# Kernel tuning notes

Measured on AMD Instinct MI355X. Metric: run time of the kernel, lower is better.

The kernel has to match this reference:

```python
"""Two interleaved layers of a conditioned hybrid decoder trunk.

Layer i uses token mixer (i mod 2): 0 = HGRN2 gated linear recurrence with state
expansion (chunkwise), 1 = chunked causal gMLP spatial gating. Every layer is wrapped
by a macaron pair of half-step SwiGLU FFNs. Each of the three sub-layers uses sandwich
RMSNorm (pre and post) and adaLN shift / scale / gate from a per-sequence vector c.

Inputs: x (BATCH, SEQ, D_MODEL) float32, c (BATCH, D_MODEL) float32, plus weights.
Output: (BATCH, SEQ, D_MODEL).
"""
import functools
import jax, jax.numpy as jnp
from jax import lax


D_MODEL = 1024
BATCH = 2
SEQ = 16384
DEPTH = 2

N_MIXERS = 2
N_SUB = 3
EPS = 1e-6

HG_KDIM = 128
HG_HEADS = D_MODEL // HG_KDIM
HG_VDIM = D_MODEL // HG_HEADS
HG_F = HG_HEADS * HG_KDIM
HG_CHUNK = 64

GM_FFN = 6 * D_MODEL
GM_HALF = GM_FFN // 2
GM_GROUPS = 8
GM_GDIM = GM_HALF // GM_GROUPS
GM_CHUNK = 128

D_FF = ((8 * D_MODEL // 3 + 127) // 128) * 128

N_HGRN = (DEPTH + 1) // 2
N_GMLP = DEPTH // 2


def rms_norm(h, g):
    hf = h.astype(jnp.float32)
    y = hf * lax.rsqrt(jnp.mean(hf * hf, axis=-1, keepdims=True) + EPS)
    return (y * g.astype(jnp.float32)).astype(h.dtype)


def layer_norm(h, g, b):
    hf = h.astype(jnp.float32)
    mu = jnp.mean(hf, axis=-1, keepdims=True)
    d = hf - mu
    y = d * lax.rsqrt(jnp.mean(d * d, axis=-1, keepdims=True) + EPS)
    return (y * g.astype(jnp.float32) + b.astype(jnp.float32)).astype(h.dtype)


def swiglu(h, w_in, w_out):
    a, b = jnp.split(h @ w_in, 2, axis=-1)
    return (jax.nn.silu(a) * b) @ w_out


def hgrn2_mix(h, w_in, w_out, out_norm, lb):
    """HGRN2: f = lb + (1-lb) sigmoid(W_f x), k = 1 - f, S_t = diag(f_t) S_{t-1} + k_t i_t^T,
    o_t = S_t^T q_t, per-head RMSNorm, output gate silu(g). Chunkwise over HG_CHUNK."""
    B, S, _ = h.shape
    f32 = jnp.float32
    proj = h @ w_in
    q, f, i, g = jnp.split(proj, [HG_F, 2 * HG_F, 2 * HG_F + D_MODEL], axis=-1)
    q = jax.nn.silu(q.astype(f32))
    fx = f.astype(f32)
    log_f = jnp.logaddexp(jnp.log(lb), jnp.log1p(-lb) + jax.nn.log_sigmoid(fx))
    k = (1.0 - lb) * jax.nn.sigmoid(-fx)
    nc = S // HG_CHUNK

    def to_chunks(t, d):
        return t.reshape(B, nc, HG_CHUNK, HG_HEADS, d).transpose(1, 0, 3, 2, 4)

    qc = to_chunks(q, HG_KDIM)
    kc = to_chunks(k, HG_KDIM)
    vc = to_chunks(i.astype(f32), HG_VDIM)
    bc = jnp.cumsum(to_chunks(log_f, HG_KDIM), axis=3)
    causal = jnp.tril(jnp.ones((HG_CHUNK, HG_CHUNK), bool))[:, :, None]

    def step(state, inp):
        qb, kb, vb, bb = inp
        o_inter = jnp.einsum('bhtk,bhkv->bhtv', qb * jnp.exp(bb), state)
        diff = bb[:, :, :, None, :] - bb[:, :, None, :, :]
        decay = jnp.exp(jnp.where(causal, diff, -jnp.inf))
        scores = jnp.einsum('bhtk,bhtsk,bhsk->bhts', qb, decay, kb)
        o_intra = jnp.einsum('bhts,bhsv->bhtv', scores, vb)
        b_last = bb[:, :, -1:, :]
        k_dec = kb * jnp.exp(b_last - bb)
        new_state = state * jnp.exp(b_last[:, :, 0, :, None]) + jnp.einsum('bhsk,bhsv->bhkv', k_dec, vb)
        return new_state, o_inter + o_intra

    state0 = jnp.zeros((B, HG_HEADS, HG_KDIM, HG_VDIM), f32)
    _, o = lax.scan(step, state0, (qc, kc, vc, bc))
    o = o.transpose(1, 0, 3, 2, 4).reshape(B, S, HG_HEADS, HG_VDIM)
    gate = jax.nn.silu(g.astype(f32)).reshape(B, S, HG_HEADS, HG_VDIM)
    o = rms_norm(o, out_norm) * gate
    return o.reshape(B, S, D_MODEL).astype(h.dtype) @ w_out


def gmlp_mix(h, w_in, b_in, ln_g, ln_b, w_s, b_s, w_out):
    """Chunked causal gMLP: z = gelu(x W + b), [u, v] = z, v = LN(v),
    out = u * (W_s v + b_s) with W_s lower-triangular per channel group within 128-chunks."""
    B, S, _ = h.shape
    z = jax.nn.gelu(h @ w_in + b_in)
    u, v = jnp.split(z, 2, axis=-1)
    v = layer_norm(v, ln_g, ln_b)
    nc = S // GM_CHUNK
    vc = v.reshape(B, nc, GM_CHUNK, GM_GROUPS, GM_GDIM)
    ws = w_s * jnp.tril(jnp.ones((GM_CHUNK, GM_CHUNK), w_s.dtype))[None]
    vm = jnp.einsum('gts,bnsgc->bntgc', ws, vc) + b_s.T[None, None, :, :, None]
    return (u * vm.reshape(B, S, GM_HALF)) @ w_out


def sublayer(x, fn, pre_g, post_g, shift, scale, gate, res_w):
    h = rms_norm(x, pre_g) * (1.0 + scale) + shift
    return x + res_w * gate * rms_norm(fn(h), post_g)


def setup_inputs(seed: int = 0) -> dict:
    key = jax.random.key(seed)
    ks = jax.random.split(key, 24)
    f32 = jnp.float32

    def nrm(k, shape, s):
        return s * jax.random.normal(k, shape, f32)

    return {
        "x": nrm(ks[0], (BATCH, SEQ, D_MODEL), 1.0),
        "c": nrm(ks[1], (BATCH, D_MODEL), 1.0),
        "ada_w": nrm(ks[2], (DEPTH, D_MODEL, 3 * N_SUB * D_MODEL), 0.5 * D_MODEL ** -0.5),
        "ada_b": nrm(ks[3], (DEPTH, 3 * N_SUB * D_MODEL), 0.02),
        "norm_pre": 1.0 + nrm(ks[4], (DEPTH, N_SUB, D_MODEL), 0.02),
        "norm_post": 1.0 + nrm(ks[5], (DEPTH, N_SUB, D_MODEL), 0.02),
        "ffn_w_in": nrm(ks[6], (DEPTH, 2, D_MODEL, 2 * D_FF), D_MODEL ** -0.5),
        "ffn_w_out": nrm(ks[7], (DEPTH, 2, D_FF, D_MODEL), D_FF ** -0.5),
        "hg_w_in": nrm(ks[8], (N_HGRN, D_MODEL, 2 * HG_F + 2 * D_MODEL), D_MODEL ** -0.5),
        "hg_w_out": nrm(ks[9], (N_HGRN, D_MODEL, D_MODEL), D_MODEL ** -0.5),
        "hg_out_norm": 1.0 + nrm(ks[10], (N_HGRN, HG_VDIM), 0.02),
        "hg_lb": nrm(ks[11], (DEPTH + 1, HG_F), 0.1),
        "gm_w_in": nrm(ks[12], (N_GMLP, D_MODEL, GM_FFN), D_MODEL ** -0.5),
        "gm_b_in": nrm(ks[13], (N_GMLP, GM_FFN), 0.02),
        "gm_ln_g": 1.0 + nrm(ks[14], (N_GMLP, GM_HALF), 0.02),
        "gm_ln_b": nrm(ks[15], (N_GMLP, GM_HALF), 0.02),
        "gm_w_s": nrm(ks[16], (N_GMLP, GM_GROUPS, GM_CHUNK, GM_CHUNK), GM_CHUNK ** -0.5),
        "gm_b_s": 1.0 + nrm(ks[17], (N_GMLP, GM_GROUPS, GM_CHUNK), 0.02),
        "gm_w_out": nrm(ks[18], (N_GMLP, GM_HALF, D_MODEL), GM_HALF ** -0.5),
    }


def reference(x, c, ada_w, ada_b, norm_pre, norm_post, ffn_w_in, ffn_w_out,
              hg_w_in, hg_w_out, hg_out_norm, hg_lb,
              gm_w_in, gm_b_in, gm_ln_g, gm_ln_b, gm_w_s, gm_b_s, gm_w_out):
    B = x.shape[0]
    lb_all = jnp.cumsum(jax.nn.softmax(hg_lb.astype(jnp.float32), axis=0), axis=0)
    cond = jax.nn.silu(c)
    for i in range(DEPTH):
        mod = (cond @ ada_w[i] + ada_b[i]).reshape(B, 3 * N_SUB, D_MODEL)[:, :, None, :]
        j = i // N_MIXERS
        if i % N_MIXERS == 0:
            mixer = functools.partial(hgrn2_mix, w_in=hg_w_in[j], w_out=hg_w_out[j],
                                      out_norm=hg_out_norm[j], lb=lb_all[i])
        else:
            mixer = functools.partial(gmlp_mix, w_in=gm_w_in[j], b_in=gm_b_in[j], ln_g=gm_ln_g[j],
                                      ln_b=gm_ln_b[j], w_s=gm_w_s[j], b_s=gm_b_s[j], w_out=gm_w_out[j])
        fns = (functools.partial(swiglu, w_in=ffn_w_in[i, 0], w_out=ffn_w_out[i, 0]),
               mixer,
               functools.partial(swiglu, w_in=ffn_w_in[i, 1], w_out=ffn_w_out[i, 1]))
        res_ws = (0.5, 1.0, 0.5)
        for s in range(N_SUB):
            x = sublayer(x, fns[s], norm_pre[i, s], norm_post[i, s],
                         mod[:, 3 * s], mod[:, 3 * s + 1], mod[:, 3 * s + 2], res_ws[s])
    return x
```

## Files before the change

kernel.hip:

```cpp
#include <hip/hip_runtime.h>
#include <hip/hip_cooperative_groups.h>
#include <cstdio>
#include <cstdint>
namespace cg = cooperative_groups;
__device__ __forceinline__ int TID() { int t = threadIdx.x; asm volatile("" : "+v"(t)); return t; }
__device__ __forceinline__ int BID() { int b = blockIdx.x; asm volatile("" : "+s"(b)); return b; }
#ifndef GEMM_WGM
#define GEMM_WGM 8
#endif
namespace pg8 {
#define PG8_LAS __attribute__((address_space(3)))
typedef unsigned short bf16_t;
typedef short bf16x8 __attribute__((ext_vector_type(8)));
typedef float f32x4 __attribute__((ext_vector_type(4)));
typedef unsigned u32x4 __attribute__((ext_vector_type(4)));
constexpr int BM = 256, BK = 64, HALF = 128, HTB = HALF * BK * 2  , STAGE_BYTES = 8 * HTB, NXCD = 8, WGM = GEMM_WGM;

__host__ __device__ __forceinline__ int lds_byte(int r, int c) { const int st = (r >> 4) * 2 + (c >> 5), rr = r & 15, cc = c & 31, ob = rr * 64 + cc * 2; return st * 1024 + (ob ^ (((ob >> 9) & 1) << 5)); }
__host__ __device__ __forceinline__ void stage_rc(int b, int& R, int& C) { const int st = b / 1024, sb = b % 1024, swz = sb ^ (((sb >> 9) & 1) << 5); R = (st >> 1) * 16 + swz / 64; C = (st & 1) * 32 + (swz % 64) / 2; }
__host__ __device__ __forceinline__ int perm32(int rho) { const int n = rho >> 4, i = rho & 15; return 8 * (i >> 2) + 4 * n + (i & 3); }

struct Unit { int pm, pn; };
struct Gemm { const bf16_t* A; const bf16_t* Bt; int M, N, K; };

// ... 234 lines not shown

__device__ __forceinline__ float frcp(float x) { return __builtin_amdgcn_rcpf(x); }
__device__ __forceinline__ float fexp(float x) { return __builtin_amdgcn_exp2f(x * 1.4426950408889634f); }
__device__ __forceinline__ float flog(float x) { return __builtin_amdgcn_logf(x) * 0.6931471805599453f; }
__device__ __forceinline__ float silu_f(float x) { return x * frcp(1.f + fexp(-x)); }
__device__ __forceinline__ float gelu_f(float x) { const float u = 1.5957691216f * (x + 0.044715f * x * x * x); return x * frcp(1.f + fexp(-u)); }
__device__ __forceinline__ f32x4 sigmoid4(const f32x4 x) {
    f32x4 r;
#pragma unroll
    for (int j = 0; j < 4; ++j) r[j] = __builtin_amdgcn_rcpf(1.f + __builtin_amdgcn_exp2f(x[j] * -1.4426950408889634f));
    return r;
}
__device__ __forceinline__ f32x4 silu4(const f32x4 x) { return x * sigmoid4(x); }
__device__ __forceinline__ f32x4 gelu4(const f32x4 x) { const f32x4 u = (x + x * x * x * 0.044715f) * 1.5957691216f; return x * sigmoid4(u); }
typedef _Float16 f16x2 __attribute__((ext_vector_type(2)));
__device__ __forceinline__ unsigned pk_h2(float a, float b) { f16x2 v; v.x = (_Float16)a; v.y = (_Float16)b; return __builtin_bit_cast(unsigned, v); }
__device__ __forceinline__ float h_lo(unsigned w) { return (float)__builtin_bit_cast(f16x2, w).x; }
__device__ __forceinline__ float h_hi(unsigned w) { return (float)__builtin_bit_cast(f16x2, w).y; }
__device__ __forceinline__ float bf_lo(unsigned w) { return __uint_as_float(w << 16); }
__device__ __forceinline__ float bf_hi(unsigned w) { return __uint_as_float(w & 0xffff0000u); }
__device__ __forceinline__ float bf1(unsigned short h) { return __uint_as_float(((unsigned)h) << 16); }
__device__ __forceinline__ u32x4 pack8(const f32x4 a, const f32x4 b) { u32x4 w; w.x = cvt_pk_bf16(a[0], a[1]); w.y = cvt_pk_bf16(a[2], a[3]); w.z = cvt_pk_bf16(b[0], b[1]); w.w = cvt_pk_bf16(b[2], b[3]); return w; }
#define DPP_ADD(v_, ctrl_, rm_) v_ += __builtin_bit_cast(float, __builtin_amdgcn_update_dpp(0, __builtin_bit_cast(int, v_), ctrl_, rm_, 0xF, false))
__device__ __forceinline__ float wave_sum(float v) {
    DPP_ADD(v, 0xB1, 0xF);
    DPP_ADD(v, 0x4E, 0xF);
    DPP_ADD(v, 0x141, 0xF);
    DPP_ADD(v, 0x140, 0xF);
    DPP_ADD(v, 0x142, 0xA);
    DPP_ADD(v, 0x143, 0xC);
    return __builtin_bit_cast(float, __builtin_amdgcn_readlane(__builtin_bit_cast(int, v), 63));
}
#define LDS_WAIT() asm volatile("s_waitcnt lgkmcnt(0)" ::: "memory")
#define LDS_BARRIER() do { asm volatile("s_waitcnt lgkmcnt(0)" ::: "memory"); __builtin_amdgcn_s_barrier(); asm volatile("" ::: "memory"); } while (0)

struct Epi {
    static constexpr bool PERM = true, AFTER_DRAIN = false;
    int mode_in;
    __device__ __forceinline__ void operator()(const f32x4 (&acc)[2][2][4][2], const pg8::Unit& u_in, int wr, int wc, int fr, int fq) const {
        if (mode_in == 7) return;
        const CAS Params* kp = KP();
        unsigned char* ws = kp->ws;
        pg8::Unit u = u_in; const int mode = mode_in & 7;
        if (mode_in & 8) { u.pm = 0; u.pn = u_in.pn & 3; }
        const int row0 = u.pm * 256 + wr * 64 + fr;
        if (mode == 0) {
            bf16_t* o0 = (bf16_t*)(ws + OFF_YH); constexpr int ldc = D;
            const int col0 = u.pn * 256 + wc * 32 + 8 * fq;
#pragma unroll
            for (int ai = 0; ai < 2; ++ai)
#pragma unroll
                for (int m = 0; m < 4; ++m) { bf16_t* rowp = o0 + (size_t)(row0 + ai * 128 + m * 16) * ldc + col0;
#pragma unroll
                    for (int bj = 0; bj < 2; ++bj) *(u32x4*)(rowp + bj * 128) = pack8(acc[ai][bj][m][0], acc[ai][bj][m][1]); }
        } else if (mode == 1) {
            bf16_t* o0 = (bf16_t*)(ws + OFF_R1); constexpr int ldc = DFF;
            const int col0 = u.pn * 128 + wc * 32 + 8 * fq;
#pragma unroll
            for (int ai = 0; ai < 2; ++ai)
#pragma unroll
                for (int m = 0; m < 4; ++m) { bf16_t* rowp = o0 + (size_t)(row0 + ai * 128 + m * 16) * ldc + col0;
                    const f32x4 r0 = silu4(acc[ai][0][m][0]) * acc[ai][1][m][0], r1 = silu4(acc[ai][0][m][1]) * acc[ai][1][m][1];
                    *(u32x4*)rowp = pack8(r0, r1); }
        } else if (mode == 2) {
            bf16_t* o0 = (bf16_t*)(ws + OFF_R1); bf16_t* o1 = (bf16_t*)(ws + OFF_R1 + 64 * MiB); bf16_t* o2 = (bf16_t*)(ws + OFF_R1 + 128 * MiB); bf16_t* o3 = (bf16_t*)(ws + OFF_R2 + 128 * MiB);
            bf16_t* f0 = (bf16_t*)(ws + OFF_R2); const float* p0 = kp->in[11];
            const int sect = u.pn >> 2;
            const int col0 = (u.pn & 3) * 256 + wc * 32 + 8 * fq;
            if (sect == 1) {
#pragma unroll
                for (int bj = 0; bj < 2; ++bj) {
                    const int c = col0 + bj * 128;
                    f32x4 lbv[2], omv[2];
#pragma unroll
                    for (int n = 0; n < 2; ++n) {
                        const f32x4 a0 = *(const f32x4*)(p0 + c + 4 * n), a1 = *(const f32x4*)(p0 + 1024 + c + 4 * n), a2 = *(const f32x4*)(p0 + 2048 + c + 4 * n);
#pragma unroll
                        for (int j = 0; j < 4; ++j) { const float mx = fmaxf(a0[j], fmaxf(a1[j], a2[j])); const float e0 = fexp(a0[j] - mx), e1 = fexp(a1[j] - mx), e2 = fexp(a2[j] - mx);
                            const float lb = e0 / (e0 + e1 + e2); lbv[n][j] = lb; omv[n][j] = 1.f - lb; }
                    }
#pragma unroll
                    for (int ai = 0; ai < 2; ++ai)
#pragma unroll
                        for (int m = 0; m < 4; ++m) { const size_t off = (size_t)(row0 + ai * 128 + m * 16) * 1024 + c;
                            f32x4 l0, l1;
                            const f32x4 g0 = sigmoid4(acc[ai][bj][m][0]), g1 = sigmoid4(acc[ai][bj][m][1]);
#pragma unroll
                            for (int j = 0; j < 4; ++j) { l0[j] = flog(lbv[0][j] + omv[0][j] * g0[j]); l1[j] = flog(lbv[1][j] + omv[1][j] * g1[j]); }
                            { u32x4 lw; lw.x = pk_h2(l0[0], l0[1]); lw.y = pk_h2(l0[2], l0[3]); lw.z = pk_h2(l1[0], l1[1]); lw.w = pk_h2(l1[2], l1[3]); *(u32x4*)(f0 + off) = lw; }
                            }
                }
            } else {
                bf16_t* dst = sect == 0 ? o0 : (sect == 2 ? o2 : o3);
                const bool act = sect != 2;
#pragma unroll
                for (int ai = 0; ai < 2; ++ai)
#pragma unroll
                    for (int m = 0; m < 4; ++m) { bf16_t* rowp = dst + (size_t)(row0 + ai * 128 + m * 16) * 1024 + col0;
#pragma unroll
                        for (int bj = 0; bj < 2; ++bj) { f32x4 v0 = acc[ai][bj][m][0], v1 = acc[ai][bj][m][1];
                            if (act) { v0 = silu4(v0); v1 = silu4(v1); }
                            *(u32x4*)(rowp + bj * 128) = pack8(v0, v1); } }
            }
        } else if (mode == 3) {
            bf16_t* o0 = (bf16_t*)(ws + OFF_R1); constexpr int ldc = 3072; const float* p0 = kp->in[13];
            const int col0 = u.pn * 256 + wc * 32 + 8 * fq;
            f32x4 bv[2][2];
#pragma unroll
            for (int bj = 0; bj < 2; ++bj)
#pragma unroll
                for (int n = 0; n < 2; ++n) bv[bj][n] = *(const f32x4*)(p0 + col0 + bj * 128 + 4 * n);
            u32x4 qc[2], qn[2];
            qc[0] = *(const u32x4*)(o0 + (size_t)row0 * ldc + col0); qc[1] = *(const u32x4*)(o0 + (size_t)row0 * ldc + col0 + 128); qn[0] = qc[0]; qn[1] = qc[1];
#pragma unroll
            for (int ai = 0; ai < 2; ++ai)
#pragma unroll
// ... 60 lines not shown
    else { r -= nC; src = L == 0 ? kp->in[9] : kp->in[18]; K = L == 0 ? D : 3072; N = D; dst = L == 0 ? Wb + W_HGOUT : Wb + W_GMOUT; }
    const int nblk = N >> 5, kb = r / nblk, nb = r - kb * nblk;
    const int dstrow0 = nb * 32, k0 = kb * 64;
    const int srccol0 = swz ? (((dstrow0 & 128) ? DFF : 0) + (dstrow0 >> 8) * 128 + (dstrow0 & 127)) : dstrow0;
    sp = src + (size_t)(k0 + (lane >> 5)) * N + srccol0 + (lane & 31);
    dp = dst + (size_t)(dstrow0 + (lane >> 3)) * K + k0 + 8 * (lane & 7);
}
__device__ __forceinline__ void tp_finish(const float (&R)[32], bf16_t* dp, int K, LAS float* scr, int lane) {
#pragma unroll
    for (int i = 0; i < 32; ++i) scr[(2 * i + (lane >> 5)) * 33 + (lane & 31)] = R[i];
    LDS_WAIT(); asm volatile("" ::: "memory");
    const int c = lane & 7;
    float tv[4][8];
#pragma unroll
    for (int j = 0; j < 4; ++j) { const LAS float* s = scr + (8 * c) * 33 + (lane >> 3) + 8 * j;
#pragma unroll
        for (int e8 = 0; e8 < 8; ++e8) tv[j][e8] = s[e8 * 33]; }
#pragma unroll
    for (int j = 0; j < 4; ++j) {
        u32x4 o; o.x = cvt_pk_bf16(tv[j][0], tv[j][1]); o.y = cvt_pk_bf16(tv[j][2], tv[j][3]); o.z = cvt_pk_bf16(tv[j][4], tv[j][5]); o.w = cvt_pk_bf16(tv[j][6], tv[j][7]);
        *(u32x4*)(dp + (size_t)(8 * j) * K) = o; }
    LDS_WAIT(); asm volatile("" ::: "memory");
}
__device__ __forceinline__ void prep_weights(LAS unsigned char* lds, int L) {
    const CAS Params* kp = KP();
    const int lane = TID() & 63, wave = TID() >> 6;
    LAS float* scr = (LAS float*)(lds + wave * 8448);
    bf16_t* Wb = (bf16_t*)(kp->ws + OFF_W);
    const int gw = BID() * 8 + wave, NGW = gridDim.x * 8;
    const int total = 2 * 2816 + 2 * 1408 + (L == 0 ? 2048 + 512 : 3072 + 1536);
    for (int it = gw; it < total; it += 2 * NGW) {
        const bool hasB = it + NGW < total;
        const float *spA, *spB; bf16_t *dpA, *dpB; int NA, NB, KA, KB;
        tp_params(kp, L, Wb, it, lane, spA, NA, dpA, KA);
        tp_params(kp, L, Wb, hasB ? it + NGW : it, lane, spB, NB, dpB, KB);
        float RA[32], RB[32];
#pragma unroll
        for (int i = 0; i < 32; ++i) RA[i] = spA[(size_t)(2 * i) * NA];
#pragma unroll
        for (int i = 0; i < 32; ++i) RB[i] = hasB ? spB[(size_t)(2 * i) * NB] : 0.f;
        tp_finish(RA, dpA, KA, scr, lane);
        if (hasB) tp_finish(RB, dpB, KB, scr, lane);
    }
}
__device__ __forceinline__ void mod_gemv(LAS unsigned char* lds) {
    const CAS Params* kp = KP(); const float* cin = kp->in[1]; const float* adaw = kp->in[2]; const float* adab = kp->in[3];
    const int tid = TID(), lane = tid & 63, wave = tid >> 6;
    LAS float* cond = (LAS float*)(lds + 73728);
    LAS float* red = (LAS float*)(lds + 73728 + 8192);
    float* mod = (float*)(kp->ws + OFF_MOD);
    __syncthreads();
    for (int i = tid; i < 2048; i += 512) cond[i] = silu_f(cin[i]);
    __syncthreads();
    for (int it = BID(); it < 144; it += gridDim.x) {
        const int l = it / 72, n = (it - l * 72) * 128 + 2 * lane;
        const float* w = adaw + (size_t)l * D * 9216 + n;
        const int k0 = wave * 128;
        f32x2v a0 = (f32x2v){0.f, 0.f}, a1 = a0;
#pragma unroll 32
        for (int k = 0; k < 128; ++k) { const f32x2v wv = *(const f32x2v*)(w + (size_t)(k0 + k) * 9216); a0 += wv * cond[k0 + k]; a1 += wv * cond[1024 + k0 + k]; }
        *(LAS f32x2v*)(red + (wave * 2 + 0) * 128 + 2 * lane) = a0; *(LAS f32x2v*)(red + (wave * 2 + 1) * 128 + 2 * lane) = a1;
        __syncthreads();
        if (tid < 256) { const int b = tid >> 7, ln = tid & 127; float sacc = 0.f;
#pragma unroll
            for (int w8 = 0; w8 < 8; ++w8) sacc += red[(w8 * 2 + b) * 128 + ln];
            const int n2 = (it - l * 72) * 128 + ln;
            mod[(size_t)(l * 2 + b) * 9216 + n2] = sacc + adab[l * 9216 + n2]; }
        __syncthreads();
    }
}

#ifndef XBF16
#define XBF16 1
#endif
__device__ __forceinline__ void norm_phase(int upd_l, int upd_s, int h_l, int h_s, int xsrc, int xdst, bool dummy, int vc) {
    const CAS Params* kp = KP(); unsigned char* ws = kp->ws; const float* npre = kp->in[4]; const float* npost = kp->in[5];
    const unsigned char* xin = xsrc == 0 ? (const unsigned char*)kp->in[0] : (xsrc == 1 || !XBF16) ? (const unsigned char*)kp->out : (const unsigned char*)(ws + OFF_R2);
    unsigned char* xout = dummy ? (ws + OFF_R2 + 64 * MiB) : ((xdst == 2 && XBF16) ? (ws + OFF_R2) : (unsigned char*)kp->out);
    const bool in_f32 = !XBF16 || xsrc == 0, out_f32 = !XBF16 || xdst == 3;
    const int lane = TID() & 63, wave = TID() >> 6;
#ifndef PROBE
#define PROBE 0
#endif
    const int bid_ = BID();
    if (PROBE == 15 && ((bid_ >> 3) & 1)) return;
    const int gw = (PROBE == 15 ? ((bid_ & 7) + 8 * (bid_ >> 4)) : bid_) * 8 + wave, NGW = (PROBE == 15 ? gridDim.x / 2 : gridDim.x) * 8;
    const float* mod = (const float*)(ws + OFF_MOD);
    const bf16_t* y = (const bf16_t*)(ws + OFF_YH);
    bf16_t* h = dummy ? (bf16_t*)(ws + OFF_R2 + 128 * MiB) : (bf16_t*)(ws + OFF_YH);
    const bool upd = upd_l >= 0, hh = h_l >= 0;
    const bool aff = gridDim.x == 256 && PROBE != 15;
    const int ax = vc & 7, aj = vc >> 3;
    for (int b = 0; b < 2; ++b) {
        if (aff && b != (ax >> 2)) continue;
        f32x4 A1[4], A2[4], A3[4];
#pragma unroll
        for (int j = 0; j < 4; ++j) { A1[j] = (f32x4){0.f, 0.f, 0.f, 0.f}; A2[j] = A1[j]; A3[j] = A1[j]; }
        if (upd) { const float rw = upd_s == 1 ? 1.0f : 0.5f;
            const f32x4* gate = (const f32x4*)(mod + ((size_t)(upd_l * 2 + b) * 9 + 3 * upd_s + 2) * D) + lane; const f32x4* post = (const f32x4*)(npost + (size_t)(upd_l * 3 + upd_s) * D) + lane;
#pragma unroll
            for (int j = 0; j < 4; ++j) A1[j] = gate[64 * j] * post[64 * j] * rw; }
        if (hh) { const f32x4* shift = (const f32x4*)(mod + ((size_t)(h_l * 2 + b) * 9 + 3 * h_s + 0) * D) + lane; const f32x4* scale = (const f32x4*)(mod + ((size_t)(h_l * 2 + b) * 9 + 3 * h_s + 1) * D) + lane;
            const f32x4* pre = (const f32x4*)(npre + (size_t)(h_l * 3 + h_s) * D) + lane;
#pragma unroll
            for (int j = 0; j < 4; ++j) { A2[j] = pre[64 * j] * (scale[64 * j] + 1.0f); A3[j] = shift[64 * j]; } }
        f32x4 v0[4], v1[4], v2[4], v3[4]; u32x2 xb0[4], xb1[4], xb2[4], xb3[4], yb0[4], yb1[4], yb2[4], yb3[4];
#define NP_LOAD(ROW_, V_, XB_, YB_) do { \
            if (in_f32) { const f32x4* xr_ = (const f32x4*)(xin + (size_t)(ROW_) * D * 4) + lane; _Pragma("unroll") for (int j = 0; j < 4; ++j) V_[j] = xr_[64 * j]; } \
            else { const u32x2* xr_ = (const u32x2*)(xin + (size_t)(ROW_) * D * 2) + lane; _Pragma("unroll") for (int j = 0; j < 4; ++j) XB_[j] = xr_[64 * j]; } \
            if (upd) { const u32x2* yr_ = (const u32x2*)(y + (size_t)(ROW_) * D) + lane; _Pragma("unroll") for (int j = 0; j < 4; ++j) YB_[j] = yr_[64 * j]; } } while (0)
#define NP_PROC(ROW_, V_, XB_, YB_) do { \
            if (!in_f32) { _Pragma("unroll") for (int j = 0; j < 4; ++j) V_[j] = (f32x4){h_lo(XB_[j].x), h_hi(XB_[j].x), h_lo(XB_[j].y), h_hi(XB_[j].y)}; } \
            if (upd) { \
                f32x4 yv[4]; float ss = 0.f; \
                _Pragma("unroll") for (int j = 0; j < 4; ++j) { const u32x2 w = YB_[j]; yv[j] = (f32x4){bf_lo(w.x), bf_hi(w.x), bf_lo(w.y), bf_hi(w.y)}; ss += (yv[j][0] * yv[j][0] + yv[j][1] * yv[j][1]) + (yv[j][2] * yv[j][2] + yv[j][3] * yv[j][3]); } \
                const float rstd = rsqrtf(wave_sum(ss) * (1.0f / D) + EPS); \
                _Pragma("unroll") for (int j = 0; j < 4; ++j) V_[j] += A1[j] * yv[j] * rstd; \
                if (out_f32) { f32x4* xo = (f32x4*)(xout + (size_t)(ROW_) * D * 4) + lane; _Pragma("unroll") for (int j = 0; j < 4; ++j) xo[64 * j] = V_[j]; } \
                else { u32x2* xo = (u32x2*)(xout + (size_t)(ROW_) * D * 2) + lane; _Pragma("unroll") for (int j = 0; j < 4; ++j) { u32x2 w; w.x = pk_h2(V_[j][0], V_[j][1]); w.y = pk_h2(V_[j][2], V_[j][3]); xo[64 * j] = w; } } \
            } \
            if (hh) { \
                float ss = 0.f; \
                _Pragma("unroll") for (int j = 0; j < 4; ++j) ss += (V_[j][0] * V_[j][0] + V_[j][1] * V_[j][1]) + (V_[j][2] * V_[j][2] + V_[j][3] * V_[j][3]); \
                const float rstd = rsqrtf(wave_sum(ss) * (1.0f / D) + EPS); \
                u32x2* ho = (u32x2*)(h + (size_t)(ROW_) * D) + lane; \
                _Pragma("unroll") for (int j = 0; j < 4; ++j) { const f32x4 o = V_[j] * rstd * A2[j] + A3[j]; u32x2 w; w.x = cvt_pk_bf16(o[0], o[1]); w.y = cvt_pk_bf16(o[2], o[3]); ho[64 * j] = w; } \
            } } while (0)
#pragma unroll
        for (int j = 0; j < 4; ++j) { v0[j] = (f32x4){0.f, 0.f, 0.f, 0.f}; v1[j] = v0[j]; v2[j] = v0[j]; v3[j] = v0[j]; xb0[j] = (u32x2){0u, 0u}; xb1[j] = xb0[j]; xb2[j] = xb0[j]; xb3[j] = xb0[j]; yb0[j] = xb0[j]; yb1[j] = xb0[j]; yb2[j] = xb0[j]; yb3[j] = xb0[j]; }
        const int rbeg = aff ? 4096 * ax + 128 * aj + 16 * wave : b * SEQ + gw, rend = aff ? rbeg + 16 : (b + 1) * SEQ, rstep = aff ? 1 : NGW;
        if (rbeg < rend) NP_LOAD(rbeg, v0, xb0, yb0);
        if (rbeg + rstep < rend) NP_LOAD(rbeg + rstep, v1, xb1, yb1);
        if (rbeg + 2 * rstep < rend) NP_LOAD(rbeg + 2 * rstep, v2, xb2, yb2);
        for (int row = rbeg; row < rend; row += 4 * rstep) {
            if (row + 3 * rstep < rend) NP_LOAD(row + 3 * rstep, v3, xb3, yb3);
            NP_PROC(row, v0, xb0, yb0);
            if (row + 4 * rstep < rend) NP_LOAD(row + 4 * rstep, v0, xb0, yb0);
            if (row + rstep < rend) NP_PROC(row + rstep, v1, xb1, yb1);
            if (row + 5 * rstep < rend) NP_LOAD(row + 5 * rstep, v1, xb1, yb1);
            if (row + 2 * rstep < rend) NP_PROC(row + 2 * rstep, v2, xb2, yb2);
            if (row + 6 * rstep < rend) NP_LOAD(row + 6 * rstep, v2, xb2, yb2);
            if (row + 3 * rstep < rend) NP_PROC(row + 3 * rstep, v3, xb3, yb3);
        }
#undef NP_PROC
#undef NP_LOAD
    }
}

#define MFMA16(a, b, c) __builtin_amdgcn_mfma_f32_16x16x32_bf16((a), (b), (c), 0, 0, 0)
__device__ __forceinline__ void hgrn_phase(LAS unsigned char* lds, const bool full, const int dmode = 0) {
    const bool dummy = dmode != 0;
    const CAS Params* kpar = KP(); unsigned char* ws = kpar->ws; const float* onorm = kpar->in[10];
    constexpr int QM = 0, KM = 17408, QI = 34816, STO = 52224, PP = 87040, VTO = 96256, KDT = 114688, SEG = 133120, BL = 137216, RED = 137728;
    const int tid = TID(), lane = tid & 63, wave = __builtin_amdgcn_readfirstlane(tid >> 6), fr = lane & 15, fq = lane >> 4;
    const int kp = tid & 63, sg = tid >> 6;
    const bf16_t* qs = (const bf16_t*)(ws + OFF_R1); const bf16_t* kkp = (const bf16_t*)(ws + OFF_R1 + 64 * MiB); const bf16_t* ivp = (const bf16_t*)(ws + OFF_R1 + 128 * MiB);
    const bf16_t* lfp = (const bf16_t*)(ws + OFF_R2);   const bf16_t* gsp = (const bf16_t*)(ws + OFF_R2 + 128 * MiB);
    bf16_t* og = (bf16_t*)(ws + OFF_R1);
    f32x4* Lbuf = (f32x4*)(ws + OFF_YH); float* logDbuf = (float*)(ws + OFF_YH + 16 * MiB);
    LAS float* segs = (LAS float*)(lds + SEG); LAS float* blv = (LAS float*)(lds + BL); LAS float* red = (LAS float*)(lds + RED);
    const int vcu_ = __builtin_amdgcn_readfirstlane((int)*(volatile LAS unsigned*)(lds + LDS_BYTES - 8));
    const int item0 = gridDim.x == 256 ? (((vcu_ & 7) >> 2) * 8 + (vcu_ >> 5)) * 16 + 4 * (vcu_ & 3) + ((vcu_ >> 3) & 3) : BID();
    for (int item = item0; item < 256; item += gridDim.x) {
        const int bh = item >> 4, sc = item & 15, b = bh >> 3, hd = bh & 7;
        const size_t tok0 = (size_t)b * SEQ + (size_t)sc * 1024;
        f32x4 S[8];
#pragma unroll
        for (int vt = 0; vt < 8; ++vt) S[vt] = (f32x4){0.f, 0.f, 0.f, 0.f};
        f32x2v logD2 = (f32x2v){0.f, 0.f};
        __syncthreads();
        if (full) {
            f32x4 suff = (f32x4){0.f, 0.f, 0.f, 0.f};
            f32x4 La[8], Lb[8], lda, ldb;
#define HG_LLOAD(I_, L_, LD_) do { const int pit_ = bh * 16 + (I_); LD_ = *(const f32x4*)(logDbuf + pit_ * 128 + 16 * wave + fq * 4); \
                _Pragma("unroll") for (int vt = 0; vt < 8; ++vt) L_[vt] = Lbuf[(size_t)(pit_ * 8 + vt) * 512 + tid]; } while (0)
#pragma unroll
            for (int vt = 0; vt < 8; ++vt) { La[vt] = (f32x4){0.f, 0.f, 0.f, 0.f}; Lb[vt] = La[vt]; }
            lda = La[0]; ldb = La[0];
            if (sc > 0) HG_LLOAD(sc - 1, La, lda);
            for (int i = sc - 1; i >= 0; --i) {
                if (i > 0) HG_LLOAD(i - 1, Lb, ldb);
                asm volatile("" : "+v"(La[0]), "+v"(La[1]), "+v"(La[2]), "+v"(La[3]), "+v"(La[4]), "+v"(La[5]), "+v"(La[6]), "+v"(La[7]), "+v"(lda));
                const f32x4 pk = (f32x4){fexp(suff[0]), fexp(suff[1]), fexp(suff[2]), fexp(suff[3])};
#pragma unroll
                for (int vt = 0; vt < 8; ++vt) { S[vt] += La[vt] * pk; La[vt] = Lb[vt]; }
                suff += lda; lda = ldb; }
#undef HG_LLOAD
#pragma unroll
            for (int vt = 0; vt < 8; ++vt) { u32x2 w; w.x = cvt_pk_bf16(S[vt][0], S[vt][1]); w.y = cvt_pk_bf16(S[vt][2], S[vt][3]);
                *(LAS u32x2*)(lds + STO + (16 * vt + fr) * 272 + (16 * wave + fq * 4) * 2) = w; }
        }
        f32x2v lf2[8]; unsigned v2[8], q2[8];
#define HG_LOAD(CI) do { const size_t gb_ = (tok0 + (size_t)(CI) * 64 + sg * 8) * 1024 + hd * 128 + 2 * kp; \
            _Pragma("unroll") for (int i = 0; i < 8; ++i) { { const unsigned lw_ = *(const unsigned*)(lfp + gb_ + (size_t)i * 1024); lf2[i] = (f32x2v){h_lo(lw_), h_hi(lw_)}; } v2[i] = *(const unsigned*)(ivp + gb_ + (size_t)i * 1024); \
                q2[i] = full ? *(const unsigned*)(qs + gb_ + (size_t)i * 1024) : 0u; } } while (0)
        f32x4 onv[4];
#pragma unroll
        for (int j = 0; j < 4; ++j) onv[j] = *(const f32x4*)(onorm + 16 * ((wave >> 2) * 4 + j) + fq * 4);
        HG_LOAD(0);
        for (int ci = 0; ci < 16; ++ci) {
            const size_t t0 = tok0 + (size_t)ci * 64;
            f32x2v run = (f32x2v){0.f, 0.f}, kraw[8];
#pragma unroll
            for (int i = 0; i < 8; ++i) { kraw[i] = (f32x2v){1.f - fexp(lf2[i].x), 1.f - fexp(lf2[i].y)}; run += lf2[i]; lf2[i] = run; }
            *(LAS f32x2v*)(segs + sg * 128 + 2 * kp) = run;
            LDS_BARRIER();
            f32x2v prefix = (f32x2v){0.f, 0.f}, bmid = prefix, blast = prefix;
#pragma unroll
            for (int s_ = 0; s_ < 8; ++s_) { const f32x2v sv = *(const LAS f32x2v*)(segs + s_ * 128 + 2 * kp); if (s_ < sg) prefix += sv; if (s_ < 4) bmid += sv; blast += sv; }
            if (sg == 0) { *(LAS f32x2v*)(blv + 2 * kp) = blast; logD2 += blast; }
            if (dmode != 3) {
                unsigned kda[4], kdb[4], vta[4], vtb[4];
#pragma unroll
                for (int i = 0; i < 8; i += 2) {
                    const f32x2v bb0 = prefix + lf2[i], bb1 = prefix + lf2[i + 1];
                    const float ka0 = kraw[i].x, kb0 = kraw[i].y, ka1 = kraw[i + 1].x, kb1 = kraw[i + 1].y;
// ... 69 lines not shown
              for (int j = 0; j < 4; ++j) yb[0][j] = FRAG(VTO, 16 * j + fr, 144, 0);
              const f32x4 bl4 = *(const LAS f32x4*)(lds + BL + (16 * wave + fq * 4) * 4);
              const f32x4 dk = (f32x4){fexp(bl4[0]), fexp(bl4[1]), fexp(bl4[2]), fexp(bl4[3])};
#pragma unroll
              for (int vt = 0; vt < 8; ++vt) S[vt] = S[vt] * dk;
              PIN4(xkd[0], xkd[1], yp[0], yp[1]);
#pragma unroll
              for (int bi = 0; bi < 4; ++bi) { const int ks = bi >> 1, hf = bi & 1, cb = bi & 1, nb = cb ^ 1;
                  if (bi < 3) {
#pragma unroll
                      for (int j = 0; j < 4; ++j) yb[nb][j] = FRAG(VTO, 16 * (((bi + 1) & 1) * 4 + j) + fr, 144, (bi + 1) >> 1); }
                  PIN4(yb[cb][0], yb[cb][1], yb[cb][2], yb[cb][3]);
                  if (full && hf == vh) {
#pragma unroll
                      for (int j = 0; j < 4; ++j) O[j] = MFMA16(yb[cb][j], yp[ks], O[j]); }
#pragma unroll
                  for (int j = 0; j < 4; ++j) S[hf * 4 + j] = MFMA16(xkd[ks], yb[cb][j], S[hf * 4 + j]); } }
#undef FRAG
#undef PIN5
#undef PIN4
            if (full) {
#pragma unroll
                for (int vt = 0; vt < 8; ++vt) { u32x2 w; w.x = cvt_pk_bf16(S[vt][0], S[vt][1]); w.y = cvt_pk_bf16(S[vt][2], S[vt][3]);
                    *(LAS u32x2*)(lds + STO + (16 * vt + fr) * 272 + (16 * wave + fq * 4) * 2) = w; }
                float ssq = 0.f;
#pragma unroll
                for (int j = 0; j < 4; ++j) ssq += (O[j][0] * O[j][0] + O[j][1] * O[j][1]) + (O[j][2] * O[j][2] + O[j][3] * O[j][3]);
                ssq += __shfl_xor(ssq, 16); ssq += __shfl_xor(ssq, 32);
                if (fq == 0) red[vh * 64 + 16 * tt + fr] = ssq;
                LDS_BARRIER();
                const float rstd = rsqrtf((red[16 * tt + fr] + red[64 + 16 * tt + fr]) * (1.0f / 128.0f) + EPS);
#pragma unroll
                for (int j = 0; j < 4; ++j) { const int v0 = 16 * (vh * 4 + j) + fq * 4;
                    const f32x4 o = O[j] * rstd * onv[j] * (f32x4){bf_lo(g2[j].x), bf_hi(g2[j].x), bf_lo(g2[j].y), bf_hi(g2[j].y)};
                    u32x2 w; w.x = cvt_pk_bf16(o[0], o[1]); w.y = cvt_pk_bf16(o[2], o[3]);
                    if (!dummy) *(u32x2*)(og + orow + v0) = w; }
            }
        }
        if (!full) {
#pragma unroll
            for (int vt = 0; vt < 8; ++vt) Lbuf[(size_t)(item * 8 + vt) * 512 + tid] = S[vt];
            if (sg == 0) *(f32x2v*)(logDbuf + item * 128 + 2 * kp) = logD2;
        }
    }
}

__device__ __forceinline__ void spatial_phase(LAS unsigned char* lds, const int dmode = 0) {
    const bool dummy = dmode != 0;
    const CAS Params* kp = KP(); unsigned char* ws = kp->ws; const float* lng = kp->in[14]; const float* lnb = kp->in[15]; const float* wsp = kp->in[16]; const float* bsp = kp->in[17];
    constexpr int WM = 0, VN0 = 34816, VNH = 52224, MU = 139264;
    const int tid = TID(), lane = tid & 63, wave = __builtin_amdgcn_readfirstlane(tid >> 6), fr = lane & 15, fq = lane >> 4;
    bf16_t* u = (bf16_t*)(ws + OFF_R1); const bf16_t* vT = (const bf16_t*)(ws + OFF_R2); const f32x2v* part = (const f32x2v*)(ws + OFF_PART);
    const int c = BID(), G = (int)gridDim.x;
    const int vcu_ = __builtin_amdgcn_readfirstlane((int)*(volatile LAS unsigned*)(lds + LDS_BYTES - 8));
    const bool aff = G == 256;
    const int g = aff ? ((vcu_ >> 3) & 7) : (c & 7), n0 = aff ? 32 * (vcu_ & 7) + (vcu_ >> 6) : (c >> 3), nstep = aff ? 4 : ((G + 7 - g) >> 3);
    int nitems = aff ? 8 : (n0 < 256 ? (256 - n0 + nstep - 1) / nstep : 0);
    if (nitems > 8) nitems = 8;
    if (nitems == 0) return;
    __syncthreads();
    for (int e = tid; e < nitems * 128; e += 512) { const int it = e >> 7, tk = e & 127; const size_t tok = (size_t)(n0 + it * nstep) * 128 + tk;
        float s_ = 0.f, q_ = 0.f;
#pragma unroll
        for (int pi = 0; pi < 24; ++pi) { const f32x2v v_ = part[(size_t)pi * T + tok]; s_ += v_.x; q_ += v_.y; }
        const float m_ = s_ * (1.0f / 3072.0f), var_ = q_ * (1.0f / 3072.0f) - m_ * m_;
        LAS float* mu_ = (LAS float*)(lds + MU + it * 1024); mu_[tk] = m_; mu_[128 + tk] = rsqrtf(var_ + EPS); }
    f32x4 wst[8];
#pragma unroll
    for (int i = 0; i < 8; ++i) { const int idx = tid + 512 * i, t = idx >> 5, s4 = (idx & 31) * 4; wst[i] = *(const f32x4*)(wsp + (size_t)(g * 128 + t) * 128 + s4); }
    asm volatile("" : "+v"(wst[0]), "+v"(wst[1]), "+v"(wst[2]), "+v"(wst[3]), "+v"(wst[4]), "+v"(wst[5]), "+v"(wst[6]), "+v"(wst[7]));
#pragma unroll
    for (int i = 0; i < 8; ++i) { const int idx = tid + 512 * i, t = idx >> 5, s4 = (idx & 31) * 4;
        const f32x4 w = wst[i];
        u32x2 o; o.x = cvt_pk_bf16(s4 + 0 <= t ? w[0] : 0.f, s4 + 1 <= t ? w[1] : 0.f); o.y = cvt_pk_bf16(s4 + 2 <= t ? w[2] : 0.f, s4 + 3 <= t ? w[3] : 0.f);
        *(LAS u32x2*)(lds + WM + t * 272 + s4 * 2) = o; }
    u32x4 rawA[6], rawB[6]; float lgA[6], lgB[6], lbA[6], lbB[6];
#define SP_LOAD(HI_, RAW_, LG_, LB_) do { const int n_ = n0 + ((HI_) >> 1) * nstep, h_ = (HI_) & 1; _Pragma("unroll") for (int i = 0; i < 6; ++i) { const int piece = tid + 512 * i, cl = piece >> 4, s8 = (piece & 15) * 8; const int ch = g * 384 + h_ * 192 + cl; \
        RAW_[i] = *(const u32x4*)(vT + ((size_t)n_ * 3072 + ch) * 128 + s8); LG_[i] = lng[ch]; LB_[i] = lnb[ch]; } } while (0)
    const int nst = 2 * nitems;
    SP_LOAD(0, rawA, lgA, lbA);
    SP_LOAD(1, rawB, lgB, lbB);
    const float bs = bsp[g * 128 + 16 * wave + fr];
    const int nks = (wave >> 1) + 1;
    __syncthreads();
#define SP_STAGE(HI_, RAW_, LG_, LB_) do { \
        const int it_ = (HI_) >> 1, half_ = (HI_) & 1, n_ = n0 + it_ * nstep; \
        if (dmode != 3) { const LAS float* mu = (const LAS float*)(lds + MU + it_ * 1024); const int s8 = (tid & 15) * 8;     \
          const f32x4 m0 = *(const LAS f32x4*)(mu + s8), m1 = *(const LAS f32x4*)(mu + s8 + 4), r0 = *(const LAS f32x4*)(mu + 128 + s8), r1 = *(const LAS f32x4*)(mu + 128 + s8 + 4); \
          _Pragma("unroll") for (int i = 0; i < 6; ++i) { const int piece = tid + 512 * i, cl = piece >> 4; \
            const int j = cl & 31, lrow = (cl & ~31) + ((j >> 2) & 1) * 16 + (j >> 3) * 4 + (j & 3); \
            f32x4 a = (f32x4){bf_lo(RAW_[i].x), bf_hi(RAW_[i].x), bf_lo(RAW_[i].y), bf_hi(RAW_[i].y)}, bq = (f32x4){bf_lo(RAW_[i].z), bf_hi(RAW_[i].z), bf_lo(RAW_[i].w), bf_hi(RAW_[i].w)}; \
            a = (a - m0) * r0 * LG_[i] + LB_[i]; bq = (bq - m1) * r1 * LG_[i] + LB_[i]; \
            *(LAS u32x4*)(lds + VN0 + half_ * VNH + lrow * 272 + s8 * 2) = pack8(a, bq); } } \
        LDS_BARRIER(); \
        if ((HI_) + 2 < nst) SP_LOAD((HI_) + 2, RAW_, LG_, LB_); \
        bf16_t* ub = u + ((size_t)n_ * 128 + 16 * wave + fr) * 3072 + g * 384 + half_ * 192 + fq * 8; \
        bf16x8 yf[4]; \
        _Pragma("unroll") for (int ks = 0; ks < 4; ++ks) yf[ks] = *(const LAS bf16x8*)(lds + WM + (16 * wave + fr) * 272 + (ks * 32 + fq * 8) * 2); \
        if (dmode != 2) { \
          bf16x8 xa[2][4], xb[2][4]; \
          _Pragma("unroll") for (int ks = 0; ks < 4; ++ks) { xa[0][ks] = yf[ks]; xb[0][ks] = yf[ks]; xa[1][ks] = yf[ks]; xb[1][ks] = yf[ks]; } \
          _Pragma("unroll") for (int ks = 0; ks < 4; ++ks) if (ks < nks) { xa[0][ks] = *(const LAS bf16x8*)(lds + VN0 + half_ * VNH + fr * 272 + (ks * 32 + fq * 8) * 2); xb[0][ks] = *(const LAS bf16x8*)(lds + VN0 + half_ * VNH + (16 + fr) * 272 + (ks * 32 + fq * 8) * 2); } \
          _Pragma("unroll") for (int p2 = 0; p2 < 6; ++p2) { const int cb = p2 & 1, nb = cb ^ 1; \
            if (p2 < 5) { _Pragma("unroll") for (int ks = 0; ks < 4; ++ks) if (ks < nks) { \
                xa[nb][ks] = *(const LAS bf16x8*)(lds + VN0 + half_ * VNH + (32 * (p2 + 1) + fr) * 272 + (ks * 32 + fq * 8) * 2); \
                xb[nb][ks] = *(const LAS bf16x8*)(lds + VN0 + half_ * VNH + (32 * (p2 + 1) + 16 + fr) * 272 + (ks * 32 + fq * 8) * 2); } } \
            asm volatile("" : "+v"(xa[cb][0]), "+v"(xa[cb][1]), "+v"(xa[cb][2]), "+v"(xa[cb][3])); asm volatile("" : "+v"(xb[cb][0]), "+v"(xb[cb][1]), "+v"(xb[cb][2]), "+v"(xb[cb][3])); \
            f32x4 a0 = (f32x4){0.f, 0.f, 0.f, 0.f}, a1 = a0; \
            _Pragma("unroll") for (int ks = 0; ks < 4; ++ks) if (ks < nks) { a0 = MFMA16(xa[cb][ks], yf[ks], a0); a1 = MFMA16(xb[cb][ks], yf[ks], a1); } \
            if (!dummy) *(u32x4*)(ub + 32 * p2) = pack8(a0 + bs, a1 + bs); } } \
// ... 141 lines not shown
```

Before: 3.593 ms.

## Use nontemporal stores in GEMM epilogue, narrow mod GEMV columns, drop CU-affinity item mapping

The mode-0 and mode-1 GEMM epilogue stores become nontemporal stores, so the bf16 outputs skip cache retention. The adaLN modulation GEMV now handles 64 scalar columns per iteration over 288 iterations instead of 128 paired columns over 144, which spreads the work across more blocks. The HGRN and spatial phases drop their virtual-CU-based affinity mapping and assign items directly by block ID. The nontemporal outputs are read again by later phases, so they may lose L2 reuse, and removing the affinity mapping changes locality of the per-block working sets.

```diff
diff --git a/kernel.hip b/kernel.hip
--- a/kernel.hip
+++ b/kernel.hip
@@ -310,7 +310,7 @@
 #pragma unroll
                 for (int m = 0; m < 4; ++m) { bf16_t* rowp = o0 + (size_t)(row0 + ai * 128 + m * 16) * ldc + col0;
 #pragma unroll
-                    for (int bj = 0; bj < 2; ++bj) *(u32x4*)(rowp + bj * 128) = pack8(acc[ai][bj][m][0], acc[ai][bj][m][1]); }
+                    for (int bj = 0; bj < 2; ++bj) __builtin_nontemporal_store(pack8(acc[ai][bj][m][0], acc[ai][bj][m][1]), (u32x4*)(rowp + bj * 128)); }
         } else if (mode == 1) {
             bf16_t* o0 = (bf16_t*)(ws + OFF_R1); constexpr int ldc = DFF;
             const int col0 = u.pn * 128 + wc * 32 + 8 * fq;
@@ -319,7 +319,7 @@
 #pragma unroll
                 for (int m = 0; m < 4; ++m) { bf16_t* rowp = o0 + (size_t)(row0 + ai * 128 + m * 16) * ldc + col0;
                     const f32x4 r0 = silu4(acc[ai][0][m][0]) * acc[ai][1][m][0], r1 = silu4(acc[ai][0][m][1]) * acc[ai][1][m][1];
-                    *(u32x4*)rowp = pack8(r0, r1); }
+                    __builtin_nontemporal_store(pack8(r0, r1), (u32x4*)rowp); }
         } else if (mode == 2) {
             bf16_t* o0 = (bf16_t*)(ws + OFF_R1); bf16_t* o1 = (bf16_t*)(ws + OFF_R1 + 64 * MiB); bf16_t* o2 = (bf16_t*)(ws + OFF_R1 + 128 * MiB); bf16_t* o3 = (bf16_t*)(ws + OFF_R2 + 128 * MiB);
             bf16_t* f0 = (bf16_t*)(ws + OFF_R2); const float* p0 = kp->in[11];
@@ -486,20 +486,20 @@
     __syncthreads();
     for (int i = tid; i < 2048; i += 512) cond[i] = silu_f(cin[i]);
     __syncthreads();
-    for (int it = BID(); it < 144; it += gridDim.x) {
-        const int l = it / 72, n = (it - l * 72) * 128 + 2 * lane;
+    for (int it = BID(); it < 288; it += gridDim.x) {
+        const int col = it * 64 + lane, l = col / 9216, n = col - l * 9216;
         const float* w = adaw + (size_t)l * D * 9216 + n;
         const int k0 = wave * 128;
-        f32x2v a0 = (f32x2v){0.f, 0.f}, a1 = a0;
+        float a0 = 0.f, a1 = 0.f;
 #pragma unroll 32
-        for (int k = 0; k < 128; ++k) { const f32x2v wv = *(const f32x2v*)(w + (size_t)(k0 + k) * 9216); a0 += wv * cond[k0 + k]; a1 += wv * cond[1024 + k0 + k]; }
-        *(LAS f32x2v*)(red + (wave * 2 + 0) * 128 + 2 * lane) = a0; *(LAS f32x2v*)(red + (wave * 2 + 1) * 128 + 2 * lane) = a1;
+        for (int k = 0; k < 128; ++k) { const float wv = w[(size_t)(k0 + k) * 9216]; a0 += cond[k0 + k] * wv; a1 += cond[1024 + k0 + k] * wv; }
+        red[(wave * 2 + 0) * 64 + lane] = a0; red[(wave * 2 + 1) * 64 + lane] = a1;
         __syncthreads();
-        if (tid < 256) { const int b = tid >> 7, ln = tid & 127; float sacc = 0.f;
-#pragma unroll
-            for (int w8 = 0; w8 < 8; ++w8) sacc += red[(w8 * 2 + b) * 128 + ln];
-            const int n2 = (it - l * 72) * 128 + ln;
-            mod[(size_t)(l * 2 + b) * 9216 + n2] = sacc + adab[l * 9216 + n2]; }
+        if (tid < 128) { const int b = tid >> 6, ln = tid & 63; float s = 0.f;
+#pragma unroll
+            for (int w8 = 0; w8 < 8; ++w8) s += red[(w8 * 2 + b) * 64 + ln];
+            const int col2 = it * 64 + ln, l2 = col2 / 9216, n2 = col2 - l2 * 9216;
+            mod[(size_t)(l2 * 2 + b) * 9216 + n2] = s + adab[l2 * 9216 + n2]; }
         __syncthreads();
     }
 }
@@ -593,9 +593,7 @@
     bf16_t* og = (bf16_t*)(ws + OFF_R1);
     f32x4* Lbuf = (f32x4*)(ws + OFF_YH); float* logDbuf = (float*)(ws + OFF_YH + 16 * MiB);
     LAS float* segs = (LAS float*)(lds + SEG); LAS float* blv = (LAS float*)(lds + BL); LAS float* red = (LAS float*)(lds + RED);
-    const int vcu_ = __builtin_amdgcn_readfirstlane((int)*(volatile LAS unsigned*)(lds + LDS_BYTES - 8));
-    const int item0 = gridDim.x == 256 ? (((vcu_ & 7) >> 2) * 8 + (vcu_ >> 5)) * 16 + 4 * (vcu_ & 3) + ((vcu_ >> 3) & 3) : BID();
-    for (int item = item0; item < 256; item += gridDim.x) {
+    for (int item = BID(); item < 256; item += gridDim.x) {
         const int bh = item >> 4, sc = item & 15, b = bh >> 3, hd = bh & 7;
         const size_t tok0 = (size_t)b * SEQ + (size_t)sc * 1024;
         f32x4 S[8];
@@ -771,10 +769,8 @@
     const int tid = TID(), lane = tid & 63, wave = __builtin_amdgcn_readfirstlane(tid >> 6), fr = lane & 15, fq = lane >> 4;
     bf16_t* u = (bf16_t*)(ws + OFF_R1); const bf16_t* vT = (const bf16_t*)(ws + OFF_R2); const f32x2v* part = (const f32x2v*)(ws + OFF_PART);
     const int c = BID(), G = (int)gridDim.x;
-    const int vcu_ = __builtin_amdgcn_readfirstlane((int)*(volatile LAS unsigned*)(lds + LDS_BYTES - 8));
-    const bool aff = G == 256;
-    const int g = aff ? ((vcu_ >> 3) & 7) : (c & 7), n0 = aff ? 32 * (vcu_ & 7) + (vcu_ >> 6) : (c >> 3), nstep = aff ? 4 : ((G + 7 - g) >> 3);
-    int nitems = aff ? 8 : (n0 < 256 ? (256 - n0 + nstep - 1) / nstep : 0);
+    const int g = c & 7, n0 = c >> 3, nstep = (G + 7 - g) >> 3;
+    int nitems = n0 < 256 ? (256 - n0 + nstep - 1) / nstep : 0;
     if (nitems > 8) nitems = 8;
     if (nitems == 0) return;
     __syncthreads();
```

Measured after the change: 3.576 ms. About the same (-0.5%).
